# Kernel tuning notes

Hardware: AMD Instinct MI355X
Metric: run time of the kernel (lower is better)

## Reference

```python
"""Hybrid streaming-encoder block (Hymba-style parallel head groups).

Per layer (pre-RMSNorm, plain residual adds):
  x += 0.5 * SwiGLU_1(RMSNorm(x))                        # macaron half-step FFN
  h  = RMSNorm(x); p = h @ W_in                          # ONE combined input projection
       columns partitioned: [HGRN2 q | f | i | g] [conv B | C | h]
  HGRN2 group (4 heads, state 128x128): chunkwise gated linear recurrence
  short-conv group (512 channels): B * causal_dwconv3(C * h)
  x += concat(norm'd groups) @ W_out                     # ONE output projection
  x += CrossAttn(RMSNorm(x), RMSNorm(mem))               # 4 heads, 256 memory tokens
  x += 0.5 * SwiGLU_2(RMSNorm(x))                        # macaron half-step FFN
final RMSNorm.

Inputs: x (BATCH, SEQ, D_MODEL) f32, mem (BATCH, 256, D_MODEL) f32, parameters.
Output: (BATCH, SEQ, D_MODEL).
"""
import math
import jax, jax.numpy as jnp
from jax import lax
import numpy as np

D_MODEL = 1024
BATCH = 4
SEQ = 4096
DEPTH = 1

CHUNK = 64
MIX_WIDTH = D_MODEL
HG_WIDTH = MIX_WIDTH // 2
CONV_WIDTH = MIX_WIDTH - HG_WIDTH
HG_EXPAND = 128
HG_HEADS = HG_WIDTH // HG_EXPAND
HG_DK = HG_EXPAND
HG_DV = HG_WIDTH // HG_HEADS
CONV_K = 3
N_MEM = 256
XA_HEADS = 4
XA_HEAD_DIM = D_MODEL // XA_HEADS
D_FF = ((8 * D_MODEL // 3 + 255) // 256) * 256
IN_COLS = 4 * HG_WIDTH + 3 * CONV_WIDTH
EPS = 1e-6


def rmsnorm(x, g):
    xf = x.astype(jnp.float32)
    y = xf * lax.rsqrt(jnp.mean(xf * xf, axis=-1, keepdims=True) + EPS)
    return (y * g.astype(jnp.float32)).astype(x.dtype)


def swiglu(h, w_gu, w_down):
    gate, up = jnp.split(h @ w_gu, 2, axis=-1)
    return (jax.nn.silu(gate) * up) @ w_down


def hgrn2_chunkwise(q, log_f, k, v):
    """S_t = diag(f_t) S_{t-1} + k_t v_t^T, o_t = S_t^T q_t, in chunks of CHUNK.
    q, log_f, k: (B, T, H, DK); v: (B, T, H, DV). Returns (B, T, H, DV) float32."""
    B, T, H, DK = q.shape
    DV = v.shape[-1]
    n = T // CHUNK

    def to_chunks(a):
        return a.astype(jnp.float32).reshape(B, n, CHUNK, H, a.shape[-1]).transpose(1, 0, 3, 2, 4)

    qc, lfc, kc, vc = to_chunks(q), to_chunks(log_f), to_chunks(k), to_chunks(v)
    causal = jnp.tril(jnp.ones((CHUNK, CHUNK), dtype=bool))

    def step(S, inp):
        qb, lfb, kb, vb = inp
        b = jnp.cumsum(lfb, axis=2)
        diff = b[:, :, :, None, :] - b[:, :, None, :, :]
        decay = jnp.exp(jnp.where(causal[None, None, :, :, None], diff, -jnp.inf))
        attn = jnp.einsum('bhtk,bhtsk,bhsk->bhts', qb, decay, kb)
        o = attn @ vb + jnp.einsum('bhtk,bhkv->bhtv', qb * jnp.exp(b), S)
        b_last = b[:, :, -1:, :]
        S_new = jnp.exp(b_last[:, :, 0, :])[..., None] * S + jnp.einsum(
            'bhsk,bhsv->bhkv', kb * jnp.exp(b_last - b), vb)
        return S_new, o

    S0 = jnp.zeros((B, H, DK, DV), jnp.float32)
    _, o = lax.scan(step, S0, (qc, lfc, kc, vc))
    return o.transpose(1, 0, 3, 2, 4).reshape(B, T, H, DV)


def causal_dwconv(u, w):
    """Causal depthwise conv over positions. u: (B,T,C), w: (CONV_K, C)."""
    C = u.shape[-1]
    return lax.conv_general_dilated(
        u, w.astype(u.dtype)[:, None, :], window_strides=(1,), padding=[(CONV_K - 1, 0)],
        dimension_numbers=('NWC', 'WIO', 'NWC'), feature_group_count=C)


def token_mixing(h, w_in, lb, hg_norm, conv_w, conv_norm, w_out):
    B, T, _ = h.shape
    p = h @ w_in
    q, fz, i, g, gb, gc, u = jnp.split(
        p, np.cumsum([HG_WIDTH] * 4 + [CONV_WIDTH] * 2).tolist(), axis=-1)
    lbf = lb.astype(jnp.float32)
    f = lbf + (1.0 - lbf) * jax.nn.sigmoid(fz.astype(jnp.float32))
    log_f = jnp.log(f)
    k = 1.0 - f
    shp = (B, T, HG_HEADS, HG_DK)
    o_hg = hgrn2_chunkwise(jax.nn.silu(q).reshape(shp), log_f.reshape(shp),
                           k.reshape(shp), i.reshape(B, T, HG_HEADS, HG_DV))
    o_hg = rmsnorm(o_hg.astype(h.dtype), hg_norm).reshape(B, T, HG_WIDTH) * jax.nn.silu(g)
    o_cv = rmsnorm(gb * causal_dwconv(gc * u, conv_w), conv_norm)
    return jnp.concatenate([o_hg, o_cv], axis=-1) @ w_out


def cross_attention(h, m, wq, wkv, wo):
    B, T, _ = h.shape
    M = m.shape[1]
    q = (h @ wq).reshape(B, T, XA_HEADS, XA_HEAD_DIM)
    k, v = jnp.split(m @ wkv, 2, axis=-1)
    k = k.reshape(B, M, XA_HEADS, XA_HEAD_DIM)
    v = v.reshape(B, M, XA_HEADS, XA_HEAD_DIM)
    s = jnp.einsum('bthd,bmhd->bhtm', q, k).astype(jnp.float32) * (1.0 / math.sqrt(XA_HEAD_DIM))
    pr = jax.nn.softmax(s, axis=-1).astype(v.dtype)
    o = jnp.einsum('bhtm,bmhd->bthd', pr, v).reshape(B, T, D_MODEL)
    return o @ wo


def setup_inputs(seed: int = 0) -> dict:
    key = jax.random.key(seed)
    ks = iter(jax.random.split(key, 32))

    def nrm(shape, scale):
        return jax.random.normal(next(ks), shape, jnp.float32) * scale

    def gain(shape):
        return 1.0 + nrm(shape, 0.02)

    L = DEPTH
    return {
        "x": nrm((BATCH, SEQ, D_MODEL), 1.0),
        "mem": nrm((BATCH, N_MEM, D_MODEL), 1.0),
        "ffn1_norm": gain((L, D_MODEL)),
        "ffn1_w_gu": nrm((L, D_MODEL, 2 * D_FF), D_MODEL ** -0.5),
        "ffn1_w_down": nrm((L, D_FF, D_MODEL), D_FF ** -0.5),
        "mix_norm": gain((L, D_MODEL)),
        "w_in": nrm((L, D_MODEL, IN_COLS), D_MODEL ** -0.5),
        "lb_logits": nrm((DEPTH + 1, HG_WIDTH), 0.5),
        "hg_norm": gain((L, HG_DV)),
        "conv_w": nrm((L, CONV_K, CONV_WIDTH), CONV_K ** -0.5),
        "conv_norm": gain((L, CONV_WIDTH)),
        "w_out": nrm((L, MIX_WIDTH, D_MODEL), MIX_WIDTH ** -0.5),
        "xa_norm": gain((L, D_MODEL)),
        "mem_norm": gain((L, D_MODEL)),
        "xa_wq": nrm((L, D_MODEL, D_MODEL), D_MODEL ** -0.5),
        "xa_wkv": nrm((L, D_MODEL, 2 * D_MODEL), D_MODEL ** -0.5),
        "xa_wo": nrm((L, D_MODEL, D_MODEL), D_MODEL ** -0.5),
        "ffn2_norm": gain((L, D_MODEL)),
        "ffn2_w_gu": nrm((L, D_MODEL, 2 * D_FF), D_MODEL ** -0.5),
        "ffn2_w_down": nrm((L, D_FF, D_MODEL), D_FF ** -0.5),
        "final_norm": gain((D_MODEL,)),
    }


def reference(x, mem, ffn1_norm, ffn1_w_gu, ffn1_w_down, mix_norm, w_in, lb_logits,
              hg_norm, conv_w, conv_norm, w_out, xa_norm, mem_norm, xa_wq, xa_wkv, xa_wo,
              ffn2_norm, ffn2_w_gu, ffn2_w_down, final_norm):
    lower_bounds = jnp.cumsum(jax.nn.softmax(lb_logits.astype(jnp.float32), axis=0), axis=0)
    for l in range(DEPTH):
        x = x + 0.5 * swiglu(rmsnorm(x, ffn1_norm[l]), ffn1_w_gu[l], ffn1_w_down[l])
        x = x + token_mixing(rmsnorm(x, mix_norm[l]), w_in[l], lower_bounds[l],
                             hg_norm[l], conv_w[l], conv_norm[l], w_out[l])
        x = x + cross_attention(rmsnorm(x, xa_norm[l]), rmsnorm(mem, mem_norm[l]),
                                xa_wq[l], xa_wkv[l], xa_wo[l])
        x = x + 0.5 * swiglu(rmsnorm(x, ffn2_norm[l]), ffn2_w_gu[l], ffn2_w_down[l])
    return rmsnorm(x, final_norm)
```

## Files before the change

kernel.hip:

```cpp
#include <hip/hip_runtime.h>
#include <hip/hip_cooperative_groups.h>
#include <cstdio>
#include <cstdint>
namespace cg = cooperative_groups;
namespace pg8 {
#define PG8_LAS __attribute__((address_space(3)))
typedef unsigned short bf16_t;
typedef short bf16x8 __attribute__((ext_vector_type(8)));
typedef float f32x4 __attribute__((ext_vector_type(4)));
typedef unsigned u32x4 __attribute__((ext_vector_type(4)));
constexpr int BM = 256, BK = 64, HALF = 128, HTB = HALF * BK * 2  , STAGE_BYTES = 8 * HTB, NXCD = 8, WGM = 8;

__host__ __device__ __forceinline__ int lds_byte(int r, int c) { const int st = (r >> 4) * 2 + (c >> 5), rr = r & 15, cc = c & 31, ob = rr * 64 + cc * 2; return st * 1024 + (ob ^ (((ob >> 9) & 1) << 5)); }
__host__ __device__ __forceinline__ void stage_rc(int b, int& R, int& C) { const int st = b / 1024, sb = b % 1024, swz = sb ^ (((sb >> 9) & 1) << 5); R = (st >> 1) * 16 + swz / 64; C = (st & 1) * 32 + (swz % 64) / 2; }
__host__ __device__ __forceinline__ int perm32(int rho) { const int n = rho >> 4, i = rho & 15; return 8 * (i >> 2) + 4 * n + (i & 3); }

struct Unit { int pm, pn; };
struct Gemm { const bf16_t* A; const bf16_t* Bt; int M, N, K; };

struct StaticOrder {
    int nM, nN, nwg, G, c;
    __host__ __device__ void init(int M, int N, int G_, int c_) { nM = M / BM; nN = N / BM; nwg = nM * nN; G = G_; c = c_; }
    __host__ __device__ bool next(int i, Unit& u) const {
        const long L = (long)i * G + c; if (L >= nwg) return false;
        int wgid = (int)L; { const int q = nwg / NXCD, r = nwg % NXCD, xcd = wgid % NXCD, off = wgid / NXCD; wgid = (xcd < r ? xcd * (q + 1) : r * (q + 1) + (xcd - r) * q) + off; }
        const int nig = WGM * nN, gid = wgid / nig, fm = gid * WGM, gsz = (nM - fm) < WGM ? (nM - fm) : WGM;
        u.pm = fm + ((wgid % nig) % gsz); u.pn = (wgid % nig) / gsz; return true;
    }
    __device__ __forceinline__ void a_ready(const Unit&) const {}
    __device__ __forceinline__ void done(const Unit&) const {}
};
struct SemiDynOrder : StaticOrder {
    unsigned* q;
    PG8_LAS unsigned* slot;
    __device__ __forceinline__ bool next(int i, Unit& u) const {
        if (i < 5) return StaticOrder::next(i, u);
        if (i > 5) return false;
        const int x = c & 7;
        if (threadIdx.x == 0) { const unsigned k = __hip_atomic_fetch_add(q + 64 * x, 1u, __ATOMIC_RELAXED, __HIP_MEMORY_SCOPE_AGENT); *slot = k; }
        asm volatile("s_waitcnt vmcnt(0) lgkmcnt(0)" ::: "memory"); __builtin_amdgcn_s_barrier(); asm volatile("" ::: "memory");
        const unsigned k = *slot; const int per = nwg / NXCD, extra = per - 5 * G / NXCD;
        if ((int)k >= extra) return false;
        const int wgid = x * per + 5 * G / NXCD + (int)k;
        const int nig = WGM * nN, gid = wgid / nig, fm = gid * WGM, gsz = (nM - fm) < WGM ? (nM - fm) : WGM;
        u.pm = fm + ((wgid % nig) % gsz); u.pn = (wgid % nig) / gsz; return true;
    }
};

typedef float cvf32x2_t __attribute__((ext_vector_type(2))); typedef __bf16 cvbf16x2_t __attribute__((ext_vector_type(2)));
__device__ __forceinline__ unsigned cvt_pk_bf16(float lo, float hi) { cvf32x2_t v = {lo, hi}; cvbf16x2_t b = __builtin_convertvector(v, cvbf16x2_t); return __builtin_bit_cast(unsigned, b); }
typedef float f32x2 __attribute__((ext_vector_type(2)));
typedef unsigned wt_u32x2 __attribute__((ext_vector_type(2)));
#ifndef WT_STORES
#define WT_STORES 0
#endif
__device__ __forceinline__ void st_wt16(void* p, u32x4 v) {
#if WT_STORES
    asm volatile("global_store_dwordx4 %0, %1, off sc1\n\ts_nop 1" :: "v"(p), "v"(v) : "memory");
#else
    *(u32x4*)p = v;
#endif
}
__device__ __forceinline__ void st_wt8(void* p, wt_u32x2 v) {
#if WT_STORES && 0
    asm volatile("global_store_dwordx2 %0, %1, off sc1\n\ts_nop 1" :: "v"(p), "v"(v) : "memory");
#else
    *(wt_u32x2*)p = v;
#endif
}
template <class Epi, class Sched, bool ALIGN_EPI = false, bool SP2 = false>
__device__ __forceinline__ void gemm_phase(PG8_LAS unsigned char* lds, const Gemm g, const Sched& S, const Epi& E) {
    const int tid = threadIdx.x, wid = __builtin_amdgcn_readfirstlane(tid >> 6), lane = tid & 63, wr = wid >> 2, wc = wid & 3, fr = lane & 15, fq = lane >> 4;
    const int K = g.K, nt = K / BK;
    unsigned voffA[2], voffB[2];
#pragma unroll
    for (int i = 0; i < 2; ++i) { int R, C; stage_rc(tid * 16 + i * 8192, R, C); const int Rb = Epi::PERM ? ((R & ~31) + perm32(R & 31)) : R;
        voffA[i] = (unsigned)(R * K + C) * 2u; voffB[i] = (unsigned)(Rb * K + C) * 2u; }
    const size_t kstep = (size_t)(BK * 2);
    const size_t hstep = (size_t)HALF * K * 2;
    const size_t tstep = 2 * hstep;
    const unsigned ldsw = (unsigned)wid * 1024u;
    const int aoff = lds_byte(wr * 64 + fr, fq * 8), boff = lds_byte(wc * 32 + fr, fq * 8);
#define PG8_SA(b, h) (((b) * 2 + (h)) * HTB)
#define PG8_SB(b, h) ((4 + (b) * 2 + (h)) * HTB)
#define PG8_STAGE(bufoff, gbase, voff) do { _Pragma("unroll") for (int _i = 0; _i < 2; ++_i) \
        __builtin_amdgcn_global_load_lds((const unsigned*)((const char*)(gbase) + (voff)[_i]), (PG8_LAS unsigned*)(lds + (bufoff) + ldsw + _i * 8192), 16, 0, 0); } while (0)
#define PG8_LDA(dst, b, h) do { _Pragma("unroll") for (int m = 0; m < 4; ++m) _Pragma("unroll") for (int k = 0; k < 2; ++k) dst[m][k] = *(const PG8_LAS bf16x8*)(lds + PG8_SA(b, h) + aoff + m * 2048 + k * 1024); } while (0)
#define PG8_LDB(dst, b, h) do { _Pragma("unroll") for (int n = 0; n < 2; ++n) _Pragma("unroll") for (int k = 0; k < 2; ++k) dst[n][k] = *(const PG8_LAS bf16x8*)(lds + PG8_SB(b, h) + boff + n * 2048 + k * 1024); } while (0)
#define PG8_MMA(ai, bj, At, Bt) do { __builtin_amdgcn_s_setprio(1); _Pragma("unroll") for (int m = 0; m < 4; ++m) _Pragma("unroll") for (int n = 0; n < 2; ++n) _Pragma("unroll") for (int k = 0; k < 2; ++k) \
        acc[ai][bj][m][n] = __builtin_amdgcn_mfma_f32_16x16x32_bf16(Bt[n][k], At[m][k], acc[ai][bj][m][n], 0, 0, 0); __builtin_amdgcn_s_setprio(0); } while (0)
#define PG8_WAIT_V(n) asm volatile("s_waitcnt vmcnt(" #n ")" ::: "memory")
#define PG8_WAIT_L(n) asm volatile("s_waitcnt lgkmcnt(" #n ")" ::: "memory")
#define PG8_BAR __builtin_amdgcn_s_barrier()
#define PG8_SCHED __builtin_amdgcn_sched_barrier(0)
    Unit cur, nxt; int ui = 0;
    if (!S.next(0, cur)) return;
    f32x4 acc[2][2][4][2];
#pragma unroll
    for (int a = 0; a < 2; ++a)
#pragma unroll
        for (int b = 0; b < 2; ++b)
#pragma unroll
            for (int m = 0; m < 4; ++m)
#pragma unroll
                for (int n = 0; n < 2; ++n) acc[a][b][m][n] = (f32x4){0.f, 0.f, 0.f, 0.f};
    bf16x8 At[4][2], B0[2][2], B1[2][2];
    const char* cA = (const char*)g.A + (size_t)cur.pm * tstep; const char* cB = (const char*)g.Bt + (size_t)cur.pn * tstep;
    S.a_ready(cur);
    if constexpr (SP2) {
        PG8_STAGE(PG8_SB(0, 0), cB, voffB); PG8_STAGE(PG8_SB(0, 1), cB + hstep, voffB); PG8_STAGE(PG8_SA(0, 0), cA, voffA); PG8_STAGE(PG8_SA(0, 1), cA + hstep, voffA);
        if (wr == 1) PG8_BAR;
        PG8_WAIT_V(2); PG8_BAR;
        PG8_STAGE(PG8_SB(1, 0), cB + kstep, voffB); PG8_STAGE(PG8_SA(1, 0), cA + kstep, voffA); PG8_STAGE(PG8_SB(1, 1), cB + hstep + kstep, voffB);
        PG8_WAIT_V(6); PG8_BAR;
    } else {
        PG8_STAGE(PG8_SB(0, 0), cB, voffB); PG8_STAGE(PG8_SA(0, 0), cA, voffA); PG8_STAGE(PG8_SB(0, 1), cB + hstep, voffB); PG8_STAGE(PG8_SA(0, 1), cA + hstep, voffA);
        if (wr == 1) PG8_BAR;
        PG8_WAIT_V(4); PG8_BAR;
        PG8_STAGE(PG8_SB(1, 0), cB + kstep, voffB); PG8_STAGE(PG8_SA(1, 0), cA + kstep, voffA); PG8_STAGE(PG8_SB(1, 1), cB + hstep + kstep, voffB);
        PG8_WAIT_V(6); PG8_BAR;
    }
    for (;;) {
        const bool has_next = S.next(ui + 1, nxt);
        const char* nA = has_next ? (const char*)g.A + (size_t)nxt.pm * tstep : cA; const char* nB = has_next ? (const char*)g.Bt + (size_t)nxt.pn * tstep : cB;
        for (int t = 0; t < nt; t += 2) {
            const bool last = (t == nt - 2);
            const char* a1 = cA + (size_t)(t + 1) * kstep;
            const char* a2 = last ? nA : cA + (size_t)(t + 2) * kstep; const char* b2 = last ? nB : cB + (size_t)(t + 2) * kstep;
            const char* a3 = a2 + kstep; const char* b3 = b2 + kstep;
// ... 193 lines not shown
        if (grp == 1) {
            float lb[2][2][4];
#pragma unroll
            for (int bj = 0; bj < 2; ++bj)
#pragma unroll
                for (int n = 0; n < 2; ++n) { const int c = cbase + bj * HALF + n * 4; const f32x4 l0 = *(const f32x4*)(lbl + c), l1 = *(const f32x4*)(lbl + 512 + c);
#pragma unroll
                    for (int j = 0; j < 4; ++j) lb[bj][n][j] = fsigm(l0[j] - l1[j]); }
#pragma unroll
            for (int ai = 0; ai < 2; ++ai)
#pragma unroll
                for (int m = 0; m < 4; ++m) { const int row = row0 + ai * HALF + m * 16; const float rs = row_rs(ssq, row);
#pragma unroll
                    for (int bj = 0; bj < 2; ++bj) { f16x4 o[2];
#pragma unroll
                        for (int n = 0; n < 2; ++n) { const f32x4 p = acc[ai][bj][m][n] * rs;
#pragma unroll
                            for (int j = 0; j < 4; ++j) { const float l = lb[bj][n][j]; const float f = l + (1.f - l) * fsigm(p[j]); o[n][j] = (_Float16)__logf(f); } }
                        const u32x2 a0 = __builtin_bit_cast(u32x2, o[0]), a1 = __builtin_bit_cast(u32x2, o[1]); u32x4 w; w.x = a0.x; w.y = a0.y; w.z = a1.x; w.w = a1.y;
                        *(u32x4*)(LF + (size_t)row * 512 + cbase + bj * HALF) = w; } }
            return;
        }
        bf16_t* dst = grp == 0 ? QS : (grp == 2 ? VV : (grp == 3 ? GS : BC)); const bool act = (grp == 0) || (grp == 3);
#pragma unroll
        for (int ai = 0; ai < 2; ++ai)
#pragma unroll
            for (int m = 0; m < 4; ++m) { const int row = row0 + ai * HALF + m * 16; const float rs = row_rs(ssq, row);
#pragma unroll
                for (int bj = 0; bj < 2; ++bj) { f32x4 p0 = acc[ai][bj][m][0] * rs, p1 = acc[ai][bj][m][1] * rs;
                    if (act) { p0[0] = fsilu(p0[0]); p0[1] = fsilu(p0[1]); p0[2] = fsilu(p0[2]); p0[3] = fsilu(p0[3]); p1[0] = fsilu(p1[0]); p1[1] = fsilu(p1[1]); p1[2] = fsilu(p1[2]); p1[3] = fsilu(p1[3]); }
                    u32x4 w; w.x = cvt_pk_bf16(p0[0], p0[1]); w.y = cvt_pk_bf16(p0[2], p0[3]); w.z = cvt_pk_bf16(p1[0], p1[1]); w.w = cvt_pk_bf16(p1[2], p1[3]);
                    *(u32x4*)(dst + (size_t)row * 512 + cbase + bj * HALF) = w; } }
    }
};
}
#define LAS __attribute__((address_space(3)))
typedef unsigned short bf16;
typedef unsigned v4u __attribute__((ext_vector_type(4)));
typedef unsigned v2u __attribute__((ext_vector_type(2)));
typedef float f32x4 __attribute__((ext_vector_type(4)));
typedef float f32x16 __attribute__((ext_vector_type(16)));
typedef short bf16x8 __attribute__((ext_vector_type(8)));
typedef short s16x4 __attribute__((ext_vector_type(4)));
constexpr int NWAVES = 8, NT = NWAVES * 64;
constexpr int M = 16384, D = 1024, FF = 2816, IC = 3584, SEQ = 4096, NB = 4, NMEM = 256;
constexpr float EPS = 1e-6f;
constexpr size_t MiB = 1u << 20;
constexpr size_t WS_SSQ = 0;
constexpr size_t WS_DEC = 512 * 1024;
constexpr size_t WS_WGU1 = 1 * MiB, WS_WD1 = 12 * MiB, WS_WIN = 18 * MiB, WS_WOUT = 25 * MiB, WS_WQ = 27 * MiB, WS_WKV = 29 * MiB, WS_WO = 33 * MiB, WS_WGU2 = 35 * MiB, WS_WD2 = 46 * MiB;
constexpr size_t WS_XB = 54 * MiB;
constexpr size_t WS_KB = 86 * MiB, WS_VT = 88 * MiB, WS_MEMN = 90 * MiB;
constexpr size_t WS_R = 96 * MiB;
constexpr size_t WS_H = WS_R;
constexpr size_t WS_QS = WS_R, WS_LF = WS_R + 16 * MiB, WS_VV = WS_R + 32 * MiB, WS_GS = WS_R + 48 * MiB, WS_BC = WS_R + 64 * MiB, WS_CU = WS_R + 80 * MiB;
constexpr size_t WS_ST = WS_R + 96 * MiB, WS_MIX = WS_R + 128 * MiB;
constexpr size_t WS_O = WS_ST;
constexpr size_t WS_END = 256 * MiB;
static_assert(WS_WD2 + (size_t)D * FF * 2 <= WS_XB && WS_MIX + (size_t)M * D * 2 <= WS_END && WS_H + (size_t)M * FF * 2 <= WS_END, "ws map");
constexpr int LDS_BYTES = 147456;
constexpr int MISC_OFF = LDS_BYTES - 64;
constexpr size_t WS_BAR = 400 * 1024, WS_CNT = WS_BAR + 16384, BAR_BYTES = 65536 + 4096;

__device__ __forceinline__ unsigned pk2(float lo, float hi) { return pg8::cvt_pk_bf16(lo, hi); }
__device__ __forceinline__ float bf2f(unsigned short u) { return __uint_as_float((unsigned)u << 16); }
__device__ __forceinline__ float wave_sum(float v) {
#pragma unroll
    for (int o = 1; o < 64; o <<= 1) v += __shfl_xor(v, o);
    return v;
}
#define LDS_WAIT() asm volatile("s_waitcnt lgkmcnt(0)" ::: "memory")
#define LBAR() do { asm volatile("s_waitcnt lgkmcnt(0)" ::: "memory"); __builtin_amdgcn_s_barrier(); asm volatile("" ::: "memory"); } while (0)

__device__ __forceinline__ int rowmap(int mode, int n0, int N) {
    if (mode == 1) { const int half = N / 2, isup = n0 >= half ? 1 : 0, j = n0 - isup * half; return (j / 128) * 256 + isup * 128 + (j % 128); }
    if (mode == 2) { if (n0 < 2560) return n0; int j = n0 - 2560; const int isu = j >= 512 ? 1 : 0; j -= isu * 512; return 2560 + (j / 128) * 256 + isu * 128 + (j % 128); }
    return n0;
}
struct P0Desc { const float* W; bf16* WT; const float* gain; float scale; int K, N, mode, item; };
__device__ __forceinline__ void p0_load(const P0Desc& d, float (&v)[32], int lane) {
    const int nblk = d.N / 32, kb = d.item / nblk, nb = d.item % nblk, k0 = 64 * kb, n0 = 32 * nb;
    const float* p = d.W + (size_t)(k0 + (lane >> 5)) * d.N + n0 + (lane & 31);
#pragma unroll
    for (int i = 0; i < 32; ++i) v[i] = p[(size_t)(2 * i) * d.N];
}
__device__ __forceinline__ void p0_store(const P0Desc& d, const float (&v)[32], LAS float* scr, int lane) {
    const int nblk = d.N / 32, kb = d.item / nblk, nb = d.item % nblk, k0 = 64 * kb, n0 = 32 * nb;
#pragma unroll
    for (int i = 0; i < 32; ++i) scr[(2 * i + (lane >> 5)) * 33 + (lane & 31)] = v[i];
    LDS_WAIT(); asm volatile("" ::: "memory");
    const int c = lane & 7; const int r0 = rowmap(d.mode, n0, d.N);
    f32x4 g0 = {d.scale, d.scale, d.scale, d.scale}, g1 = g0;
    if (d.gain) { g0 = *(const f32x4*)(d.gain + k0 + 8 * c) * d.scale; g1 = *(const f32x4*)(d.gain + k0 + 8 * c + 4) * d.scale; }
#pragma unroll
    for (int j = 0; j < 4; ++j) { const int n = (lane >> 3) + 8 * j; const LAS float* q = scr + (8 * c) * 33 + n;
        v4u o; o.x = pk2(q[0 * 33] * g0[0], q[1 * 33] * g0[1]); o.y = pk2(q[2 * 33] * g0[2], q[3 * 33] * g0[3]); o.z = pk2(q[4 * 33] * g1[0], q[5 * 33] * g1[1]); o.w = pk2(q[6 * 33] * g1[2], q[7 * 33] * g1[3]);
        pg8::st_wt16(d.WT + (size_t)(r0 + n) * d.K + k0 + 8 * c, o); }
    LDS_WAIT(); asm volatile("" ::: "memory");
}

struct Args { const float* in[21]; float* out; unsigned char* ws; int ph_lo, ph_hi; };
enum { I_X = 0, I_MEM, I_F1N, I_F1GU, I_F1D, I_MIXN, I_WIN, I_LB, I_HGN, I_CONVW, I_CONVN, I_WOUT, I_XAN, I_MEMNORM, I_WQ, I_WKV, I_WO, I_F2N, I_F2GU, I_F2D, I_FINN };

struct P0Tab { int in_w, in_g, K, N, mode, first; float scale; unsigned pad; unsigned long long wt_off; };
constexpr int PI_GU = (D / 64) * (2 * FF / 32), PI_DN = (FF / 64) * (D / 32), PI_IN = (D / 64) * (IC / 32), PI_SQ = (D / 64) * (D / 32), PI_KV = (D / 64) * (2 * D / 32);
__device__ const P0Tab P0TAB[9] = {
    {I_F1GU, I_F1N, D, 2 * FF, 1, 0, 1.f, 0u, WS_WGU1},
    {I_WKV, -1, D, 2 * D, 0, PI_GU, 1.f, 0u, WS_WKV},
    {I_F1D, -1, FF, D, 0, PI_GU + PI_KV, 1.f, 0u, WS_WD1},
    {I_WIN, I_MIXN, D, IC, 2, PI_GU + PI_KV + PI_DN, 1.f, 0u, WS_WIN},
    {I_WOUT, -1, D, D, 0, PI_GU + PI_KV + PI_DN + PI_IN, 1.f, 0u, WS_WOUT},
    {I_WQ, I_XAN, D, D, 0, PI_GU + PI_KV + PI_DN + PI_IN + PI_SQ, 0.0625f, 0u, WS_WQ},
    {I_WO, -1, D, D, 0, PI_GU + PI_KV + PI_DN + PI_IN + 2 * PI_SQ, 1.f, 0u, WS_WO},
    {I_F2GU, I_F2N, D, 2 * FF, 1, PI_GU + PI_KV + PI_DN + PI_IN + 3 * PI_SQ, 1.f, 0u, WS_WGU2},
    {I_F2D, -1, FF, D, 0, 2 * PI_GU + PI_KV + PI_DN + PI_IN + 3 * PI_SQ, 1.f, 0u, WS_WD2},
};
constexpr int P0_EARLY = PI_GU + PI_KV, P0_MID = PI_GU + PI_KV + PI_DN + PI_IN + 3 * PI_SQ, P0_GU2 = P0_MID + PI_GU, P0_ALL = P0_GU2 + PI_DN;

__device__ __forceinline__ void p0_items(const Args& a, LAS float* scr, int first, int last, int w, int nw, int lane) {
    unsigned char* ws = a.ws;
    auto desc = [&](int it) -> P0Desc {
        int mi = 0;
#pragma unroll
        for (int j = 1; j < 9; ++j) mi += (it >= P0TAB[j].first) ? 1 : 0;
        const P0Tab t = P0TAB[mi];
        P0Desc d; d.W = a.in[t.in_w]; d.WT = (bf16*)(ws + t.wt_off); d.gain = t.in_g >= 0 ? a.in[t.in_g] : nullptr; d.scale = t.scale; d.K = t.K; d.N = t.N; d.mode = t.mode; d.item = it - t.first;
        return d;
    };
    float va[32], vb[32]; int it = first + w;
    P0Desc da = desc(it < last ? it : first), db = da;
    if (it < last) p0_load(da, va, lane);
    while (it < last) {
        const int n1 = it + nw; if (n1 < last) { db = desc(n1); p0_load(db, vb, lane); }
        p0_store(da, va, scr, lane);
        if (n1 >= last) break;
        const int n2 = n1 + nw; if (n2 < last) { da = desc(n2); p0_load(da, va, lane); }
        p0_store(db, vb, scr, lane);
        it = n2;
    }
}
__device__ __forceinline__ void p0_prologue(const Args& a, LAS unsigned char* lds, int gw, int NGW, int wave, int lane) {
    unsigned char* ws = a.ws;
    LAS float* scr = (LAS float*)(lds + wave * 16384);
    p0_items(a, scr, 0, P0_EARLY, gw, NGW, lane);
    float* ssq = (float*)(ws + WS_SSQ);
    for (int m = gw; m < M; m += 2 * NGW) {
        const int m1 = m + NGW;
        const f32x4* xr0 = (const f32x4*)(a.in[I_X] + (size_t)m * D) + lane; const f32x4* xr1 = (const f32x4*)(a.in[I_X] + (size_t)(m1 < M ? m1 : m) * D) + lane; f32x4 v[4], w4[4]; float s = 0.f, s1 = 0.f;
#pragma unroll
        for (int j = 0; j < 4; ++j) { v[j] = xr0[64 * j]; w4[j] = xr1[64 * j]; }
#pragma unroll
        for (int j = 0; j < 4; ++j) { s += (v[j][0] * v[j][0] + v[j][1] * v[j][1]) + (v[j][2] * v[j][2] + v[j][3] * v[j][3]); s1 += (w4[j][0] * w4[j][0] + w4[j][1] * w4[j][1]) + (w4[j][2] * w4[j][2] + w4[j][3] * w4[j][3]); }
        s = wave_sum(s); s1 = wave_sum(s1); if (lane == 0) { ssq[m] = s; if (m1 < M) ssq[m1] = s1; }
        v2u* o = (v2u*)((bf16*)(ws + WS_XB) + (size_t)m * D) + lane;
#pragma unroll
        for (int j = 0; j < 4; ++j) { v2u w; w.x = pk2(v[j][0], v[j][1]); w.y = pk2(v[j][2], v[j][3]); o[64 * j] = w; }
        if (m1 < M) { v2u* o1 = (v2u*)((bf16*)(ws + WS_XB) + (size_t)m1 * D) + lane;
#pragma unroll
            for (int j = 0; j < 4; ++j) { v2u w; w.x = pk2(w4[j][0], w4[j][1]); w.y = pk2(w4[j][2], w4[j][3]); o1[64 * j] = w; } }
    }
    for (int m = gw; m < NB * NMEM; m += NGW) {
        const f32x4* xr = (const f32x4*)(a.in[I_MEM] + (size_t)m * D) + lane; const f32x4* gr = (const f32x4*)(a.in[I_MEMNORM]) + lane; f32x4 v[4]; float s = 0.f;
#pragma unroll
        for (int j = 0; j < 4; ++j) { v[j] = xr[64 * j]; s += (v[j][0] * v[j][0] + v[j][1] * v[j][1]) + (v[j][2] * v[j][2] + v[j][3] * v[j][3]); }
        s = wave_sum(s); const float rs = rsqrtf(s * (1.f / D) + EPS);
        v2u* o = (v2u*)((bf16*)(ws + WS_MEMN) + (size_t)m * D) + lane;
#pragma unroll
        for (int j = 0; j < 4; ++j) { const f32x4 g = gr[64 * j]; v2u w; w.x = pk2(v[j][0] * rs * g[0], v[j][1] * rs * g[1]); w.y = pk2(v[j][2] * rs * g[2], v[j][3] * rs * g[3]); o[64 * j] = w; }
    }
    for (int i = gw * 64 + lane; i < 4 * M; i += NGW * 64) ssq[M + i] = 0.f;
}

constexpr int GP = 264;
__device__ __forceinline__ void hg_a2_quad(unsigned char* ws, float* Gp, LAS unsigned char* lds, int quad, int tid) {
    const int k = tid & 127, seg = tid >> 7, lane = tid & 63, wave = tid >> 6, l15 = lane & 15, lq = lane >> 4;
    LAS float* segsum = (LAS float*)lds;
    LAS float* dl = (LAS float*)(lds + 2048);
    LAS bf16* KPt = (LAS bf16*)(lds + 2560);
    LAS bf16* Vt = KPt + 128 * GP;
    f32x4 R[8];
#pragma unroll
    for (int kt = 0; kt < 8; ++kt) R[kt] = (f32x4){0.f, 0.f, 0.f, 0.f};
#pragma unroll 1
    for (int gi = 0; gi < 4; ++gi) {
        const int unit = quad * 4 + gi, bh = unit >> 4, g = unit & 15, b = bh >> 2, h = bh & 3, row0 = b * SEQ + g * 256;
        const size_t gofs = (size_t)(row0 + seg * 64) * 512 + h * 128 + k;
        const _Float16* lfp = (const _Float16*)(ws + WS_LF) + gofs; const bf16* vp = (const bf16*)(ws + WS_VV) + gofs;
        float lf[64]; unsigned vq[32];
#pragma unroll
        for (int i = 0; i < 64; ++i) lf[i] = (float)lfp[(size_t)i * 512];
#pragma unroll
        for (int i = 0; i < 32; ++i) vq[i] = (unsigned)vp[(size_t)(2 * i) * 512] | ((unsigned)vp[(size_t)(2 * i + 1) * 512] << 16);
        if (gi > 0) { float* pp = Gp + (size_t)unit * 16384 + (size_t)(wave * 8) * 256 + lane * 4;
#pragma unroll
            for (int kt = 0; kt < 8; ++kt) *(f32x4*)(pp + kt * 256) = R[kt]; }
        float run = 0.f;
#pragma unroll
        for (int i = 0; i < 64; ++i) run += lf[i];
        segsum[seg * 128 + k] = run;
#pragma unroll
        for (int i = 0; i < 8; ++i) *(LAS v4u*)(Vt + k * GP + seg * 64 + 8 * i) = (v4u){vq[4 * i], vq[4 * i + 1], vq[4 * i + 2], vq[4 * i + 3]};
        LBAR();
        const float s0 = segsum[k], s1 = segsum[128 + k], s2 = segsum[256 + k], s3 = segsum[384 + k];
        const float pre = (seg > 0 ? s0 : 0.f) + (seg > 1 ? s1 : 0.f) + (seg > 2 ? s2 : 0.f);
        const float blast = (s0 + s1) + (s2 + s3);
        run = pre;
#pragma unroll
        for (int i8 = 0; i8 < 8; ++i8) { unsigned kp[4];
#pragma unroll
            for (int j = 0; j < 4; ++j) { const float l0 = lf[8 * i8 + 2 * j], l1 = lf[8 * i8 + 2 * j + 1]; run += l0; const float a0 = (1.f - __expf(l0)) * __expf(blast - run); run += l1; const float a1 = (1.f - __expf(l1)) * __expf(blast - run); kp[j] = pk2(a0, a1); }
            *(LAS v4u*)(KPt + k * GP + seg * 64 + 8 * i8) = (v4u){kp[0], kp[1], kp[2], kp[3]}; }
        if (seg == 0) { const float e = __expf(blast); ((float*)(ws + WS_DEC))[unit * 128 + k] = e; dl[k] = e; }
        LBAR();
#pragma unroll
        for (int kt = 0; kt < 8; ++kt) { const f32x4 d = *(const LAS f32x4*)(dl + 16 * kt + 4 * lq); R[kt] = R[kt] * d; }
#pragma unroll
        for (int ss = 0; ss < 8; ++ss) { const bf16x8 y = *(const LAS bf16x8*)(Vt + (16 * wave + l15) * GP + 32 * ss + 8 * lq);
#pragma unroll
            for (int kt = 0; kt < 8; ++kt) { const bf16x8 x = *(const LAS bf16x8*)(KPt + (16 * kt + l15) * GP + 32 * ss + 8 * lq); R[kt] = __builtin_amdgcn_mfma_f32_16x16x32_bf16(x, y, R[kt], 0, 0, 0); } }
        LBAR();
    }
    float* tp = Gp + (size_t)(256 + quad) * 16384 + (size_t)(wave * 8) * 256 + lane * 4;
#pragma unroll
    for (int kt = 0; kt < 8; ++kt) *(f32x4*)(tp + kt * 256) = R[kt];
}
template <int NR>
__device__ __forceinline__ void conv_rows(const Args& a, int r0, int rstride, int lane) {
    unsigned char* ws = a.ws; const int c0 = 8 * lane;
    const bf16* BCp = (const bf16*)(ws + WS_BC); const bf16* CUp = (const bf16*)(ws + WS_CU);
    v4u bq[NR], u0[NR], u1[NR], u2[NR];
#pragma unroll
    for (int i = 0; i < NR; ++i) { const int row = r0 + i * rstride, t = row & (SEQ - 1);
        bq[i] = *(const v4u*)(BCp + (size_t)row * 512 + c0); u0[i] = *(const v4u*)(CUp + (size_t)row * 512 + c0);
// ... 330 lines not shown
#endif
#define NREP(k) (1 + ((DUPMASK >> (k)) & 1))
__global__ void __launch_bounds__(NT, 2) hymba_fwd(Args args) {
    extern __shared__ __attribute__((aligned(16))) unsigned char lds_raw[];
    LAS unsigned char* lds = (LAS unsigned char*)lds_raw;
    const int tid = threadIdx.x, lane = tid & 63, wave = __builtin_amdgcn_readfirstlane(tid >> 6);
    const int G = gridDim.x, bx = blockIdx.x;
    const int vcu = (G % 8 == 0) ? (bx % 8) * (G / 8) + bx / 8 : bx;
    const int gw = vcu * NWAVES + wave, NGW = G * NWAVES;
    unsigned char* ws = args.ws;
    float* ssq = (float*)(ws + WS_SSQ);
    const int lo = args.ph_lo, hi = args.ph_hi;
#define IN(k) (lo <= (k) && (k) < hi)
#if FLAT_BAR
    unsigned fgen = 0;
#define SEAM(k) do { if (IN(k) && IN((k) + 1)) flat_barrier((unsigned*)(ws + WS_BAR + 65536), fgen, (unsigned)G); } while (0)
#else
#define SEAM(k) do { if (IN(k) && IN((k) + 1)) xcd_barrier(xbar); } while (0)
#endif
    bf16* XB = (bf16*)(ws + WS_XB); bf16* Hb = (bf16*)(ws + WS_H);
    if (lo < 0) cg::this_grid().sync();
    volatile LAS unsigned* MISC = (volatile LAS unsigned*)(lds + MISC_OFF);
    if (tid < 16) MISC[tid] = 0u;
    __syncthreads();
    XcdBarrier xbar = xcd_barrier_post((unsigned*)(ws + WS_BAR), MISC);

    if (IN(0)) { for (int rep = 0; rep < NREP(0); ++rep) p0_prologue(args, lds, gw, NGW, wave, lane); }
    SEAM(0);
    if (IN(1)) _Pragma("unroll") for (int rep = 0; rep < NREP(1); ++rep) {
        { pg8::Gemm g{XB, (const bf16*)(ws + WS_WGU1), M, 2 * FF, D}; pg8::StaticOrder S; S.init(M, 2 * FF, G, bx);
          pg8::EpiSwiglu E{Hb, FF, ssq}; pg8::gemm_phase<pg8::EpiSwiglu, pg8::StaticOrder, true, true>(lds, g, S, E); }
        { pg8::Gemm g{(const bf16*)(ws + WS_MEMN), (const bf16*)(ws + WS_WKV), NB * NMEM, D, D}; pg8::StaticOrder S; S.init(NB * NMEM, D, G, (bx + G - 128) % G);
          pg8::EpiScale E{(bf16*)(ws + WS_KB), D, nullptr}; pg8::gemm_phase<pg8::EpiScale, pg8::StaticOrder, true, true>(lds, g, S, E); }
        { pg8::Gemm g{(const bf16*)(ws + WS_WKV) + (size_t)D * D, (const bf16*)(ws + WS_MEMN), D, NB * NMEM, D}; pg8::StaticOrder S; S.init(D, NB * NMEM, G, (bx + G - 144) % G);
          pg8::EpiScale E{(bf16*)(ws + WS_VT), NB * NMEM, nullptr}; pg8::gemm_phase<pg8::EpiScale, pg8::StaticOrder, true, true>(lds, g, S, E); }
        if (G == 256 && bx >= 160) p0_items(args, (LAS float*)(lds + wave * 16384), P0_EARLY, P0_MID, (bx - 160) * NWAVES + wave, 96 * NWAVES, lane);
        else if (G != 256) p0_items(args, (LAS float*)(lds + wave * 16384), P0_EARLY, P0_MID, bx * NWAVES + wave, NGW, lane);
    }
    SEAM(1);
    if (IN(2)) {
        pg8::Gemm g{Hb, (const bf16*)(ws + WS_WD1), M, D, FF}; pg8::StaticOrder S; S.init(M, D, G, bx);
        pg8::EpiResid E{nullptr  , XB, ssq + M, 0.5f, nullptr}; pg8::gemm_phase<pg8::EpiResid, pg8::StaticOrder, false, true>(lds, g, S, E);
    }
    SEAM(2);
    if (IN(3)) _Pragma("unroll") for (int rep = 0; rep < NREP(3); ++rep) {
        pg8::Gemm g{XB, (const bf16*)(ws + WS_WIN), M, 2048, D}; pg8::StaticOrder S; S.init(M, 2048, G, bx);
        pg8::EpiWin E{(bf16*)(ws + WS_QS), (bf16*)(ws + WS_VV), (bf16*)(ws + WS_GS), (bf16*)(ws + WS_BC), (bf16*)(ws + WS_CU), (_Float16*)(ws + WS_LF), ssq + M, args.in[I_LB], 0};
        pg8::gemm_phase<pg8::EpiWin, pg8::StaticOrder, true, true>(lds, g, S, E);
    }
    SEAM(3);
    if (IN(4)) _Pragma("unroll") for (int rep = 0; rep < NREP(4); ++rep) {
        const int GA = (G * 3) / 4;
        if (bx < GA) {
            pg8::Gemm g{XB, (const bf16*)(ws + WS_WIN) + (size_t)2048 * D, M, 1536, D}; pg8::StaticOrder S; S.init(M, 1536, GA, bx);
            pg8::EpiWin E{(bf16*)(ws + WS_QS), (bf16*)(ws + WS_VV), (bf16*)(ws + WS_GS), (bf16*)(ws + WS_BC), (bf16*)(ws + WS_CU), (_Float16*)(ws + WS_LF), ssq + M, args.in[I_LB], 8};
            pg8::gemm_phase<pg8::EpiWin, pg8::StaticOrder, true, true>(lds, g, S, E);
        } else {
            for (int qd = bx - GA; qd < 64; qd += G - GA) hg_a2_quad(ws, args.out, lds, qd, tid);
        }
    }
    if (IN(4)) p0_items(args, (LAS float*)(lds + wave * 16384), P0_MID, P0_GU2, gw, NGW, lane);
    SEAM(4);
    if (IN(5)) _Pragma("unroll") for (int rep = 0; rep < NREP(5); ++rep) {
        if (M % (4 * NGW) == 0) { for (int r = gw; r < M; r += 4 * NGW) conv_rows<4>(args, r, NGW, lane); } else { for (int r = gw; r < M; r += NGW) conv_rows<1>(args, r, NGW, lane); }
        for (int u = vcu; u < 256; u += G) hg_c2_unit(args, args.out, lds, u, tid);
    }
    SEAM(5);
    if (IN(7)) {
        pg8::Gemm g{(const bf16*)(ws + WS_MIX), (const bf16*)(ws + WS_WOUT), M, D, D}; pg8::StaticOrder S; S.init(M, D, G, bx);
        pg8::EpiResid E{nullptr, XB, ssq + 2 * M, 1.f, nullptr}; pg8::gemm_phase<pg8::EpiResid, pg8::StaticOrder, false, true>(lds, g, S, E);
    }
    SEAM(7);
    if (IN(8)) _Pragma("unroll") for (int rep = 0; rep < NREP(8); ++rep) {
        pg8::Gemm g{XB, (const bf16*)(ws + WS_WQ), M, D, D}; pg8::StaticOrder S; S.init(M, D, G, bx);
        EpiAttn E{ws, ssq + 2 * M, nullptr}; pg8::gemm_phase<EpiAttn, pg8::StaticOrder, false, true>(lds, g, S, E);
    }
    SEAM(8);
    if (IN(10)) {
        pg8::Gemm g{(const bf16*)(ws + WS_O), (const bf16*)(ws + WS_WO), M, D, D}; pg8::StaticOrder S; S.init(M, D, G, bx);
        pg8::EpiResid E{nullptr, XB, ssq + 3 * M, 1.f, nullptr}; pg8::gemm_phase<pg8::EpiResid, pg8::StaticOrder, false, true>(lds, g, S, E);
    }
    SEAM(10);
    if (IN(11)) _Pragma("unroll") for (int rep = 0; rep < NREP(11); ++rep) {
        pg8::Gemm g{XB, (const bf16*)(ws + WS_WGU2), M, 2 * FF, D};
        pg8::EpiSwiglu E{Hb, FF, ssq + 3 * M};
        if (G == 256) { pg8::SemiDynOrder S; S.init(M, 2 * FF, G, bx); S.q = (unsigned*)(ws + WS_CNT + 49152); S.slot = (LAS unsigned*)(lds + LDS_BYTES - 128);
            pg8::gemm_phase<pg8::EpiSwiglu, pg8::SemiDynOrder, true, true>(lds, g, S, E);
            p0_items(args, (LAS float*)(lds + wave * 16384), P0_GU2, P0_ALL, gw, NGW, lane); }
        else { pg8::StaticOrder S; S.init(M, 2 * FF, G, bx); pg8::gemm_phase<pg8::EpiSwiglu, pg8::StaticOrder, true, true>(lds, g, S, E); }
        if (G != 256) p0_items(args, (LAS float*)(lds + wave * 16384), P0_GU2, P0_ALL, bx * NWAVES + wave, NGW, lane);
    }
    SEAM(11);
    if (IN(12)) {
        pg8::Gemm g{Hb, (const bf16*)(ws + WS_WD2), M, D, FF}; pg8::StaticOrder S; S.init(M, D, G, bx);
        pg8::EpiFinal E{XB, args.out, ssq + 4 * M, (unsigned*)(ws + WS_CNT), args.in[I_FINN], 0.5f}; pg8::gemm_phase<pg8::EpiFinal, pg8::StaticOrder, false, true>(lds, g, S, E);
    }
#undef IN
#undef SEAM
}

#ifndef MK_N_LAUNCHES
#define MK_N_LAUNCHES 1
#endif
extern "C" void kernel_launch(void* const* d_in, const int* in_sizes, int n_in, void* d_out, int out_size, void* d_ws, size_t ws_size, hipStream_t stream) {
    static int grid = 0;
    if (grid == 0) {
        if (n_in != 21 || out_size != M * D || ws_size < WS_END) { fprintf(stderr, "kernel_launch: unexpected problem (n_in %d out %d ws %zu)\n", n_in, out_size, ws_size); grid = -1; return; }
        int dev = 0, cus = 0, per_cu = 0;
        hipGetDevice(&dev); hipDeviceGetAttribute(&cus, hipDeviceAttributeMultiprocessorCount, dev);
        if (hipFuncSetAttribute((const void*)hymba_fwd, hipFuncAttributeMaxDynamicSharedMemorySize, LDS_BYTES) != hipSuccess) { fprintf(stderr, "kernel_launch: hipFuncSetAttribute failed\n"); grid = -1; return; }
        hipOccupancyMaxActiveBlocksPerMultiprocessor(&per_cu, (const void*)hymba_fwd, NT, LDS_BYTES);
        (void)hipGetLastError();
        if (per_cu < 1) per_cu = 1;
        grid = cus * 1;
        if (grid <= 0) grid = 256;
    }
    if (grid < 0) return;
    Args a{};
    for (int i = 0; i < 21; ++i) a.in[i] = (const float*)d_in[i];
    a.out = (float*)d_out; a.ws = (unsigned char*)d_ws;
#if MK_N_LAUNCHES == 1
    if (hipMemsetAsync((char*)d_ws + WS_BAR, 0, BAR_BYTES, stream) != hipSuccess) { fprintf(stderr, "kernel_launch: memset failed\n"); return; }
    a.ph_lo = 0; a.ph_hi = N_PHASES;
    void* kargs[] = {&a};
    hipError_t e = hipLaunchCooperativeKernel((const void*)hymba_fwd, dim3(grid), dim3(NT), kargs, LDS_BYTES, stream);
    if (e != hipSuccess) fprintf(stderr, "cooperative launch failed: %s (grid %d)\n", hipGetErrorString(e), grid);
#else
    for (int p = 0; p < N_PHASES; ++p) { a.ph_lo = p; a.ph_hi = p + 1; hipLaunchKernelGGL(hymba_fwd, dim3(grid), dim3(NT), LDS_BYTES, stream, a); }
#endif
}
```

Measured before the change: 872.3 us.

## Replace semi-dynamic GU2 scheduling with static order and offload weight prep to upper blocks

The atomic-counter SemiDynOrder schedule for the second FFN gate/up GEMM is removed and replaced with the plain static tile order. The leftover weight-transpose items (P0_GU2..P0_ALL) now run only on blocks 128 and up when the grid is 256, instead of on every block after its GEMM tiles. Nontemporal loads are added for the fp32 weight reads and the x rows in the prologue so these streaming reads pollute the cache less. The trade-off is losing dynamic load balancing on the tail tiles in exchange for no atomics or barrier and a fixed split of the extra conversion work.

```diff
diff --git a/kernel.hip b/kernel.hip
--- a/kernel.hip
+++ b/kernel.hip
@@ -29,22 +29,6 @@
     }
     __device__ __forceinline__ void a_ready(const Unit&) const {}
     __device__ __forceinline__ void done(const Unit&) const {}
-};
-struct SemiDynOrder : StaticOrder {
-    unsigned* q;
-    PG8_LAS unsigned* slot;
-    __device__ __forceinline__ bool next(int i, Unit& u) const {
-        if (i < 5) return StaticOrder::next(i, u);
-        if (i > 5) return false;
-        const int x = c & 7;
-        if (threadIdx.x == 0) { const unsigned k = __hip_atomic_fetch_add(q + 64 * x, 1u, __ATOMIC_RELAXED, __HIP_MEMORY_SCOPE_AGENT); *slot = k; }
-        asm volatile("s_waitcnt vmcnt(0) lgkmcnt(0)" ::: "memory"); __builtin_amdgcn_s_barrier(); asm volatile("" ::: "memory");
-        const unsigned k = *slot; const int per = nwg / NXCD, extra = per - 5 * G / NXCD;
-        if ((int)k >= extra) return false;
-        const int wgid = x * per + 5 * G / NXCD + (int)k;
-        const int nig = WGM * nN, gid = wgid / nig, fm = gid * WGM, gsz = (nM - fm) < WGM ? (nM - fm) : WGM;
-        u.pm = fm + ((wgid % nig) % gsz); u.pn = (wgid % nig) / gsz; return true;
-    }
 };
 
 typedef float cvf32x2_t __attribute__((ext_vector_type(2))); typedef __bf16 cvbf16x2_t __attribute__((ext_vector_type(2)));
@@ -404,7 +388,7 @@
     const int nblk = d.N / 32, kb = d.item / nblk, nb = d.item % nblk, k0 = 64 * kb, n0 = 32 * nb;
     const float* p = d.W + (size_t)(k0 + (lane >> 5)) * d.N + n0 + (lane & 31);
 #pragma unroll
-    for (int i = 0; i < 32; ++i) v[i] = p[(size_t)(2 * i) * d.N];
+    for (int i = 0; i < 32; ++i) v[i] = __builtin_nontemporal_load(p + (size_t)(2 * i) * d.N);
 }
 __device__ __forceinline__ void p0_store(const P0Desc& d, const float (&v)[32], LAS float* scr, int lane) {
     const int nblk = d.N / 32, kb = d.item / nblk, nb = d.item % nblk, k0 = 64 * kb, n0 = 32 * nb;
@@ -470,7 +454,7 @@
         const int m1 = m + NGW;
         const f32x4* xr0 = (const f32x4*)(a.in[I_X] + (size_t)m * D) + lane; const f32x4* xr1 = (const f32x4*)(a.in[I_X] + (size_t)(m1 < M ? m1 : m) * D) + lane; f32x4 v[4], w4[4]; float s = 0.f, s1 = 0.f;
 #pragma unroll
-        for (int j = 0; j < 4; ++j) { v[j] = xr0[64 * j]; w4[j] = xr1[64 * j]; }
+        for (int j = 0; j < 4; ++j) { v[j] = __builtin_nontemporal_load(xr0 + 64 * j); w4[j] = __builtin_nontemporal_load(xr1 + 64 * j); }
 #pragma unroll
         for (int j = 0; j < 4; ++j) { s += (v[j][0] * v[j][0] + v[j][1] * v[j][1]) + (v[j][2] * v[j][2] + v[j][3] * v[j][3]); s1 += (w4[j][0] * w4[j][0] + w4[j][1] * w4[j][1]) + (w4[j][2] * w4[j][2] + w4[j][3] * w4[j][3]); }
         s = wave_sum(s); s1 = wave_sum(s1); if (lane == 0) { ssq[m] = s; if (m1 < M) ssq[m1] = s1; }
@@ -967,13 +951,10 @@
     }
     SEAM(10);
     if (IN(11)) _Pragma("unroll") for (int rep = 0; rep < NREP(11); ++rep) {
-        pg8::Gemm g{XB, (const bf16*)(ws + WS_WGU2), M, 2 * FF, D};
-        pg8::EpiSwiglu E{Hb, FF, ssq + 3 * M};
-        if (G == 256) { pg8::SemiDynOrder S; S.init(M, 2 * FF, G, bx); S.q = (unsigned*)(ws + WS_CNT + 49152); S.slot = (LAS unsigned*)(lds + LDS_BYTES - 128);
-            pg8::gemm_phase<pg8::EpiSwiglu, pg8::SemiDynOrder, true, true>(lds, g, S, E);
-            p0_items(args, (LAS float*)(lds + wave * 16384), P0_GU2, P0_ALL, gw, NGW, lane); }
-        else { pg8::StaticOrder S; S.init(M, 2 * FF, G, bx); pg8::gemm_phase<pg8::EpiSwiglu, pg8::StaticOrder, true, true>(lds, g, S, E); }
-        if (G != 256) p0_items(args, (LAS float*)(lds + wave * 16384), P0_GU2, P0_ALL, bx * NWAVES + wave, NGW, lane);
+        pg8::Gemm g{XB, (const bf16*)(ws + WS_WGU2), M, 2 * FF, D}; pg8::StaticOrder S; S.init(M, 2 * FF, G, bx);
+        pg8::EpiSwiglu E{Hb, FF, ssq + 3 * M}; pg8::gemm_phase<pg8::EpiSwiglu, pg8::StaticOrder, true, true>(lds, g, S, E);
+        if (G == 256 && bx >= 128) p0_items(args, (LAS float*)(lds + wave * 16384), P0_GU2, P0_ALL, (bx - 128) * NWAVES + wave, 128 * NWAVES, lane);
+        else if (G != 256) p0_items(args, (LAS float*)(lds + wave * 16384), P0_GU2, P0_ALL, bx * NWAVES + wave, NGW, lane);
     }
     SEAM(11);
     if (IN(12)) {
```

Measured after the change: 849.0 us. -2.7%, faster.
